# Kernel tuning notes

Hardware: AMD Instinct MI355X
Metric: run time of the kernel (lower is better)

## Reference

```python
import math
import jax, jax.numpy as jnp
from jax import lax
import numpy as np


D_MODEL = 1024
BATCH = 16
SEQ = 4096
DEPTH = 1

HEAD_DIM = 64
A_HEADS = 4
A_VDIM = 2 * HEAD_DIM
B_HEADS = 8
B_KV_HEADS = 2
IDX_HEADS = 8
IDX_DIM = 64
TOPK_MAX = 256
N_BUCKETS = 32
MAX_DISTANCE = 128
D_FF = 2816
CONV_W = 3
Q_BLOCK = 128
EPS = 1e-6
MIX_WIDTH = A_HEADS * A_VDIM + B_HEADS * HEAD_DIM
IN_SIZES = (A_HEADS * 2 * HEAD_DIM, A_HEADS * 2 * HEAD_DIM, A_HEADS * A_VDIM,
            B_HEADS * HEAD_DIM, B_KV_HEADS * HEAD_DIM, B_KV_HEADS * HEAD_DIM,
            IDX_HEADS * IDX_DIM, IDX_DIM, IDX_HEADS)
IN_COLS = sum(IN_SIZES)


def rms_norm(x, g):
    xf = x.astype(jnp.float32)
    y = xf * lax.rsqrt(jnp.mean(xf * xf, axis=-1, keepdims=True) + EPS)
    return (y * g.astype(jnp.float32)).astype(x.dtype)


def t5_bucket(rel):
    n = jnp.maximum(rel, 0)
    max_exact = N_BUCKETS // 2
    nf = jnp.maximum(n, 1).astype(jnp.float32)
    large = max_exact + (jnp.log(nf / max_exact) / math.log(MAX_DISTANCE / max_exact)
                         * (N_BUCKETS - max_exact)).astype(jnp.int32)
    large = jnp.minimum(large, N_BUCKETS - 1)
    return jnp.where(n < max_exact, n, large)


def diff_attention(q, k, v, lam, lam_init, subln_g, bias_a):
    B_, S_, H, _, Dh = q.shape
    E = v.shape[-1]
    nb = S_ // Q_BLOCK
    kpos = jnp.arange(S_)
    scale = Dh ** -0.5

    def block(i):
        start = i * Q_BLOCK
        qb = lax.dynamic_slice_in_dim(q, start, Q_BLOCK, axis=1)
        qpos = start + jnp.arange(Q_BLOCK)
        rel = qpos[:, None] - kpos[None, :]
        bias = jnp.transpose(bias_a[t5_bucket(rel)], (2, 0, 1))
        logits = jnp.einsum('bthcd,bshcd->bhcts', qb, k).astype(jnp.float32) * scale
        logits = logits + bias[None, :, None].astype(jnp.float32)
        logits = jnp.where((rel >= 0)[None, None, None], logits, -jnp.inf)
        p = jax.nn.softmax(logits, axis=-1)
        attn = p[:, :, 0] - lam * p[:, :, 1]
        return jnp.einsum('bhts,bshe->bthe', attn.astype(v.dtype), v)

    out = lax.map(block, jnp.arange(nb))
    out = jnp.moveaxis(out, 0, 1).reshape(B_, S_, H, E)
    out = rms_norm(out, subln_g) * (1.0 - lam_init)
    return out.reshape(B_, S_, H * E)


def dsa_attention(q, k, v, iq, ik, iw, bias_b):
    B_, S_, HB, Dh = q.shape
    G = k.shape[2]
    R = HB // G
    topk = min(TOPK_MAX, S_ // 4)
    nb = S_ // Q_BLOCK
    kpos = jnp.arange(S_)
    scale = Dh ** -0.5

    def block(i):
        start = i * Q_BLOCK
        qb = lax.dynamic_slice_in_dim(q, start, Q_BLOCK, axis=1)
        iqb = lax.dynamic_slice_in_dim(iq, start, Q_BLOCK, axis=1)
        iwb = lax.dynamic_slice_in_dim(iw, start, Q_BLOCK, axis=1)
        qpos = start + jnp.arange(Q_BLOCK)
        causal = qpos[:, None] >= kpos[None, :]
        s_h = jax.nn.relu(jnp.einsum('bthd,bsd->bths', iqb, ik).astype(jnp.float32))
        score = jnp.einsum('bth,bths->bts', iwb.astype(jnp.float32), s_h)
        score = jnp.where(causal[None], score, -jnp.inf)
        _, idx = lax.top_k(score, topk)
        valid = idx <= qpos[None, :, None]
        kg = jax.vmap(lambda a, ix: a[ix])(k, idx)
        vg = jax.vmap(lambda a, ix: a[ix])(v, idx)
        qg = qb.reshape(B_, Q_BLOCK, G, R, Dh)
        logits = jnp.einsum('btgrd,btkgd->btgrk', qg, kg).astype(jnp.float32) * scale
        bias = bias_b[t5_bucket(qpos[None, :, None] - idx)]
        bias = jnp.transpose(bias.reshape(B_, Q_BLOCK, topk, G, R), (0, 1, 3, 4, 2))
        logits = jnp.where(valid[:, :, None, None, :], logits + bias.astype(jnp.float32), -jnp.inf)
        p = jax.nn.softmax(logits, axis=-1)
        o = jnp.einsum('btgrk,btkgd->btgrd', p.astype(vg.dtype), vg)
        return o.reshape(B_, Q_BLOCK, HB * Dh)

    out = lax.map(block, jnp.arange(nb))
    return jnp.moveaxis(out, 0, 1).reshape(B_, S_, HB * Dh)


def causal_dwconv(u, w, b):
    S_ = u.shape[1]
    up = jnp.pad(u, ((0, 0), (CONV_W - 1, 0), (0, 0)))
    y = b
    for j in range(CONV_W):
        y = y + up[:, j:j + S_] * w[j]
    return y


def setup_inputs(seed: int = 0) -> dict:
    key = jax.random.key(seed)
    ks = jax.random.split(key, 24)
    f32 = jnp.float32

    def nrm(k, shape, s):
        return jax.random.normal(k, shape, f32) * s

    L = DEPTH
    return {
        'x': nrm(ks[0], (BATCH, SEQ, D_MODEL), 1.0),
        'c': nrm(ks[1], (BATCH, D_MODEL), 1.0),
        'w_ada': nrm(ks[2], (L, D_MODEL, 6 * D_MODEL), 0.5 * D_MODEL ** -0.5),
        'b_ada': nrm(ks[3], (L, 6 * D_MODEL), 0.01),
        'g_attn': 1.0 + nrm(ks[4], (L, D_MODEL), 0.01),
        'w_in': nrm(ks[5], (L, D_MODEL, IN_COLS), D_MODEL ** -0.5),
        'q_norm_a': 1.0 + nrm(ks[6], (L, HEAD_DIM), 0.01),
        'k_norm_a': 1.0 + nrm(ks[7], (L, HEAD_DIM), 0.01),
        'q_norm_b': 1.0 + nrm(ks[8], (L, HEAD_DIM), 0.01),
        'k_norm_b': 1.0 + nrm(ks[9], (L, HEAD_DIM), 0.01),
        'lam_vecs': nrm(ks[10], (L, 4, HEAD_DIM), 0.1),
        'subln_a': 1.0 + nrm(ks[11], (L, A_VDIM), 0.01),
        'w_out': nrm(ks[12], (L, MIX_WIDTH, D_MODEL), MIX_WIDTH ** -0.5),
        'g_ffn': 1.0 + nrm(ks[13], (L, D_MODEL), 0.01),
        'w_up': nrm(ks[14], (L, D_MODEL, 2 * D_FF), D_MODEL ** -0.5),
        'conv_w': nrm(ks[15], (L, CONV_W, 2 * D_FF), CONV_W ** -0.5),
        'conv_b': nrm(ks[16], (L, 2 * D_FF), 0.01),
        'w_down': nrm(ks[17], (L, D_FF, D_MODEL), D_FF ** -0.5),
        'rel_bias': nrm(ks[18], (N_BUCKETS, A_HEADS + B_HEADS), 0.5),
    }


def reference(x, c, w_ada, b_ada, g_attn, w_in, q_norm_a, k_norm_a, q_norm_b, k_norm_b,
              lam_vecs, subln_a, w_out, g_ffn, w_up, conv_w, conv_b, w_down, rel_bias):
    B_, S_, _ = x.shape
    split_points = [int(v) for v in np.cumsum(IN_SIZES)[:-1]]
    bias_a = rel_bias[:, :A_HEADS]
    bias_b = rel_bias[:, A_HEADS:]
    for l in range(DEPTH):
        lam_init = 0.8 - 0.6 * math.exp(-0.3 * l)
        mod = jax.nn.silu(c) @ w_ada[l] + b_ada[l]
        sh_a, sc_a, gt_a, sh_f, sc_f, gt_f = jnp.split(mod, 6, axis=-1)

        h = rms_norm(x, g_attn[l]) * (1.0 + sc_a[:, None]) + sh_a[:, None]
        proj = h @ w_in[l]
        aq, ak, av, bq, bk, bv, iq, ik, iw = jnp.split(proj, split_points, axis=-1)
        aq = rms_norm(aq.reshape(B_, S_, A_HEADS, 2, HEAD_DIM), q_norm_a[l])
        ak = rms_norm(ak.reshape(B_, S_, A_HEADS, 2, HEAD_DIM), k_norm_a[l])
        av = av.reshape(B_, S_, A_HEADS, A_VDIM)
        bq = rms_norm(bq.reshape(B_, S_, B_HEADS, HEAD_DIM), q_norm_b[l])
        bk = rms_norm(bk.reshape(B_, S_, B_KV_HEADS, HEAD_DIM), k_norm_b[l])
        bv = bv.reshape(B_, S_, B_KV_HEADS, HEAD_DIM)
        iq = iq.reshape(B_, S_, IDX_HEADS, IDX_DIM)
        iw = iw * (IDX_HEADS * IDX_DIM) ** -0.5

        lv = lam_vecs[l].astype(jnp.float32)
        lam = jnp.exp(jnp.sum(lv[0] * lv[1])) - jnp.exp(jnp.sum(lv[2] * lv[3])) + lam_init

        o_a = diff_attention(aq, ak, av, lam, lam_init, subln_a[l], bias_a)
        o_b = dsa_attention(bq, bk, bv, iq, ik, iw, bias_b)
        mixed = jnp.concatenate([o_a, o_b], axis=-1) @ w_out[l]
        x = x + gt_a[:, None] * mixed

        h = rms_norm(x, g_ffn[l]) * (1.0 + sc_f[:, None]) + sh_f[:, None]
        u = causal_dwconv(h @ w_up[l], conv_w[l], conv_b[l])
        u_gate, u_val = jnp.split(u, 2, axis=-1)
        y = (jax.nn.silu(u_gate) * u_val) @ w_down[l]
        x = x + gt_f[:, None] * y
    return x
```

## Files before the change

### kernel.hip

```cpp
#include <hip/hip_runtime.h>
#include <hip/hip_cooperative_groups.h>
#include <cstdio>
#include <cstdint>
#include <cmath>
namespace cg = cooperative_groups;

namespace pg8 {
#define PG8_LAS __attribute__((address_space(3)))
typedef unsigned short bf16_t;
typedef short bf16x8 __attribute__((ext_vector_type(8)));
typedef float f32x4 __attribute__((ext_vector_type(4)));
typedef unsigned u32x4 __attribute__((ext_vector_type(4)));
constexpr int BM = 256, BK = 64, HALF = 128, HTB = HALF * BK * 2  , STAGE_BYTES = 8 * HTB, NXCD = 8, WGM = 8;

__host__ __device__ __forceinline__ int lds_byte(int r, int c) { const int st = (r >> 4) * 2 + (c >> 5), rr = r & 15, cc = c & 31, ob = rr * 64 + cc * 2; return st * 1024 + (ob ^ (((ob >> 9) & 1) << 5)); }
__host__ __device__ __forceinline__ void stage_rc(int b, int& R, int& C) { const int st = b / 1024, sb = b % 1024, swz = sb ^ (((sb >> 9) & 1) << 5); R = (st >> 1) * 16 + swz / 64; C = (st & 1) * 32 + (swz % 64) / 2; }
__host__ __device__ __forceinline__ int perm32(int rho) { const int n = rho >> 4, i = rho & 15; return 8 * (i >> 2) + 4 * n + (i & 3); }

struct Unit { int pm, pn; };
struct Gemm { const bf16_t* A; const bf16_t* Bt; int M, N, K; int a_rows = 256; };

struct StaticOrder {
    int nM, nN, nwg, G, c;
    __host__ __device__ void init(int M, int N, int G_, int c_) { nM = M / BM; nN = N / BM; nwg = nM * nN; G = G_; c = c_; }
// ... 155 lines not shown
};

__device__ __forceinline__ int otid(int wv) { int l; asm volatile("v_mbcnt_lo_u32_b32 %0, -1, 0\n\tv_mbcnt_hi_u32_b32 %0, -1, %0" : "=v"(l)); return wv * 64 + l; }
__device__ __forceinline__ float wave_sum(float v) {
#pragma unroll
    for (int o = 1; o < 64; o <<= 1) v += __shfl_xor(v, o);
    return v;
}
__device__ __forceinline__ float wave_max(float v) {
#pragma unroll
    for (int o = 1; o < 64; o <<= 1) v = fmaxf(v, __shfl_xor(v, o));
    return v;
}
__device__ __forceinline__ unsigned pk_f16(float a, float b) {
    _Float16 x = (_Float16)a, y = (_Float16)b;
    return (unsigned)__builtin_bit_cast(unsigned short, x) | ((unsigned)__builtin_bit_cast(unsigned short, y) << 16);
}
__device__ __forceinline__ int pi32(int m) { const int a = m >> 3, h = (m >> 2) & 1, c = m & 3; return 16 * (a >> 1) + 8 * h + 4 * (a & 1) + c; }
__device__ __forceinline__ int crow(int r, int hi) { return (r & 3) + 8 * (r >> 2) + 4 * hi; }
__device__ __forceinline__ int t5_bucket(int n) {
    if (n < 16) return n;
    return 16 + (n >= 19) + (n >= 21) + (n >= 24) + (n >= 27) + (n >= 31) + (n >= 35) + (n >= 40) + (n >= 46) + (n >= 52) + (n >= 59) + (n >= 67) + (n >= 77) + (n >= 87) + (n >= 99) + (n >= 113);
}
__device__ __forceinline__ s16x4 vtr(const LAS unsigned char* p) {
    return __builtin_bit_cast(s16x4, __builtin_amdgcn_ds_read_tr16_b64_v4i16((LAS s16x4*)p));
}

__device__ __forceinline__ int perm_inv(int n) { return (n & ~255) + 128 * ((n >> 5) & 1) + 32 * ((n >> 6) & 3) + (n & 31); }
__device__ __forceinline__ int perm_up(int n) { const int v = n >= DFF, m = n - (v ? DFF : 0); return (m >> 7) * 256 + 128 * v + (m & 127); }
__device__ __forceinline__ void transpose_tile(const float* W, int K, int N, int nreal, bf16_t* Bt, int k0, int n0, int permute, LAS float* scr, int tid) {
#pragma unroll
    for (int i = 0; i < 8; ++i) { const int kk = (tid >> 6) + 8 * i, nn = tid & 63, n = n0 + nn; scr[kk * 65 + nn] = (n < nreal) ? W[(size_t)(k0 + kk) * N + n] : 0.f; }
    __syncthreads();
    { const int nn = tid >> 3, c = tid & 7, n = n0 + nn, drow = permute == 1 ? perm_inv(n) : (permute == 2 ? perm_up(n) : n); const LAS float* s = scr + (8 * c) * 65 + nn;
      u32x4 o; o.x = cvt_pk_bf16(s[0], s[65]); o.y = cvt_pk_bf16(s[130], s[195]); o.z = cvt_pk_bf16(s[260], s[325]); o.w = cvt_pk_bf16(s[390], s[455]);
      *(u32x4*)(Bt + (size_t)drow * K + k0 + 8 * c) = o; }
    __syncthreads();
}
__device__ __forceinline__ void phase0(const Params& p, LAS unsigned char* lds, int wv) {
    const int tid = otid(wv);
    LAS float* sc = (LAS float*)lds;
    LAS float* scr = (LAS float*)(lds + 65536);
    LAS float* red = (LAS float*)(lds + 65536 + 16640);
    constexpr int I_IN = 16 * 48, I_OUT = 16 * 16, I_UP = 16 * 88, I_DN = 44 * 16, NIT = I_IN + I_OUT + I_UP + I_DN;
    for (int it = blockIdx.x; it < NIT; it += gridDim.x) {
        int r = it;
        if (r < I_IN) { transpose_tile(p.w_in, 1024, NREAL, NREAL, (bf16_t*)(p.ws + WS_WIN), 64 * (r / 48), 64 * (r % 48), 1, scr, tid); continue; } r -= I_IN;
        if (r < I_OUT) { transpose_tile(p.w_out, 1024, 1024, 1024, (bf16_t*)(p.ws + WS_WOUT), 64 * (r / 16), 64 * (r % 16), 0, scr, tid); continue; } r -= I_OUT;
        if (r < I_UP) { transpose_tile(p.w_up, 1024, NUP, NUP, (bf16_t*)(p.ws + WS_WUP), 64 * (r / 88), 64 * (r % 88), 2, scr, tid); continue; } r -= I_UP;
        transpose_tile(p.w_down, DFF, 1024, 1024, (bf16_t*)(p.ws + WS_WDN), 64 * (r / 16), 64 * (r % 16), 0, scr, tid);
    }
    if (blockIdx.x < 192) {
        for (int i = tid; i < 16 * 1024; i += 512) { const float v = p.c[i]; sc[i] = v / (1.f + __expf(-v)); }
        __syncthreads();
        float* mod = (float*)(p.ws + WS_MOD);
        for (int g = blockIdx.x; g < 192; g += gridDim.x) {
            const int kq = tid >> 5, col = tid & 31;
            float acc[16];
#pragma unroll
            for (int b = 0; b < 16; ++b) acc[b] = 0.f;
#pragma unroll 1
            for (int kb = 0; kb < 64; kb += 16) {
                float wv16[16];
#pragma unroll
                for (int i = 0; i < 16; ++i) wv16[i] = p.w_ada[(size_t)(kq * 64 + kb + i) * MODW + g * 32 + col];
#pragma unroll
                for (int i = 0; i < 16; ++i) { const int k = kq * 64 + kb + i;
#pragma unroll
                    for (int b = 0; b < 16; ++b) acc[b] += sc[b * 1024 + k] * wv16[i]; } }
#pragma unroll
            for (int b = 0; b < 16; ++b) red[(kq * 16 + b) * 32 + col] = acc[b];
            __syncthreads();
            { const int b = tid >> 5; float s = p.b_ada[g * 32 + col];
#pragma unroll
              for (int q = 0; q < 16; ++q) s += red[(q * 16 + b) * 32 + col];
              mod[b * MODW + g * 32 + col] = s; }
            __syncthreads();
        }
    }
}

__device__ __forceinline__ void norm_phase(const float* X, const float* gvec, const float* mod, int sc_off, int sh_off, bf16_t* H, int wv) {
    const int tid = otid(wv); const int lane = tid & 63, gw = blockIdx.x * 8 + (tid >> 6), NGW = gridDim.x * 8;
    for (int row = gw; row < MTOK; row += 2 * NGW) {
        const int row2 = row + NGW;
        const bool has2 = row2 < MTOK;
        const f32x4* xr = (const f32x4*)(X + (size_t)row * DM) + lane;
        const f32x4* xr2 = (const f32x4*)(X + (size_t)(has2 ? row2 : row) * DM) + lane;
        f32x4 v[4], w[4]; float ss = 0.f, ss2 = 0.f;
#pragma unroll
        for (int j = 0; j < 4; ++j) { v[j] = xr[64 * j]; w[j] = xr2[64 * j]; }
#pragma unroll
        for (int j = 0; j < 4; ++j) { ss += (v[j].x * v[j].x + v[j].y * v[j].y) + (v[j].z * v[j].z + v[j].w * v[j].w); ss2 += (w[j].x * w[j].x + w[j].y * w[j].y) + (w[j].z * w[j].z + w[j].w * w[j].w); }
        const float rs = 1.0f / sqrtf(wave_sum(ss) * (1.f / DM) + EPS), rs2 = 1.0f / sqrtf(wave_sum(ss2) * (1.f / DM) + EPS);
        const int b = row >> 12, b2 = (has2 ? row2 : row) >> 12;
#pragma unroll
        for (int j = 0; j < 4; ++j) { const int col = (lane + 64 * j) * 4;
            const f32x4 g4 = *(const f32x4*)(gvec + col);
            { const f32x4 s4 = *(const f32x4*)(mod + b * MODW + sc_off + col), h4 = *(const f32x4*)(mod + b * MODW + sh_off + col);
              const f32x4 y = (v[j] * rs) * g4 * (s4 + 1.0f) + h4; u32x2 o; o.x = cvt_pk_bf16(y.x, y.y); o.y = cvt_pk_bf16(y.z, y.w);
              *(u32x2*)(H + (size_t)row * DM + col) = o; }
            if (has2) { const f32x4 s4 = *(const f32x4*)(mod + b2 * MODW + sc_off + col), h4 = *(const f32x4*)(mod + b2 * MODW + sh_off + col);
              const f32x4 y = (w[j] * rs2) * g4 * (s4 + 1.0f) + h4; u32x2 o; o.x = cvt_pk_bf16(y.x, y.y); o.y = cvt_pk_bf16(y.z, y.w);
              *(u32x2*)(H + (size_t)row2 * DM + col) = o; }
        }
    }
}

struct EpiProj {
    static constexpr bool PERM = true, AFTER_DRAIN = false;
    unsigned char* ws; const float *qa, *ka, *qb, *kb;
    __device__ __forceinline__ void operator()(const f32x4 (&acc)[2][2][4][2], const Unit& u, int wr, int wc, int fr, int fq) const {
        const int G = u.pn * 4 + wc;
        if (G >= 46) return;
        int kind = 0, ld = 512, coloff = 0; unsigned char* base = ws; const float* gn = nullptr; float scale = 1.f;
        if (G < 8) { base = ws + WS_AQ; coloff = 64 * G; gn = qa; scale = QSCALE; }
        else if (G < 16) { base = ws + WS_AK; coloff = 64 * (G - 8); gn = ka; }
        else if (G < 24) { base = ws + WS_AV; coloff = 64 * (G - 16); }
        else if (G < 32) { base = ws + WS_BQ; coloff = 64 * (G - 24); gn = qb; scale = QSCALE; }
        else if (G < 34) { base = ws + WS_BK; ld = 128; coloff = 64 * (G - 32); gn = kb; }
        else if (G < 36) { base = ws + WS_BV; ld = 128; coloff = 64 * (G - 34); }
        else if (G < 44) { base = ws + WS_IQ; kind = 1; coloff = 64 * (G - 36); }
        else if (G == 44) { base = ws + WS_IK; kind = 1; ld = 64; }
        else { base = ws + WS_IW; kind = 2; }
        const int row0 = u.pm * 256 + wr * 64 + fr;
        f32x4 gv[2][2];
#pragma unroll
        for (int bj = 0; bj < 2; ++bj)
#pragma unroll
            for (int n = 0; n < 2; ++n) { gv[bj][n] = gn ? *(const f32x4*)(gn + 32 * bj + 8 * fq + 4 * n) : (f32x4){1.f, 1.f, 1.f, 1.f}; gv[bj][n] = gv[bj][n] * scale; }
#pragma unroll
        for (int ai = 0; ai < 2; ++ai)
#pragma unroll
            for (int m = 0; m < 4; ++m) {
                const size_t row = (size_t)(row0 + 128 * ai + 16 * m);
                float rs = 1.f;
                if (gn) { float ss = 0.f;
#pragma unroll
                    for (int bj = 0; bj < 2; ++bj)
#pragma unroll
                        for (int n = 0; n < 2; ++n) { const f32x4 v = acc[ai][bj][m][n]; ss += (v.x * v.x + v.y * v.y) + (v.z * v.z + v.w * v.w); }
                    ss += __shfl_xor(ss, 16); ss += __shfl_xor(ss, 32);
                    rs = __builtin_amdgcn_rsqf(ss * (1.f / 64.f) + EPS); }
                if (kind == 2) { if (fq == 0) { *(f32x4*)((float*)base + row * 8) = acc[ai][0][m][0] * 0.04419417382415922f; *(f32x4*)((float*)base + row * 8 + 4) = acc[ai][0][m][1] * 0.04419417382415922f; } }
                else {
#pragma unroll
                    for (int bj = 0; bj < 2; ++bj) { const f32x4 v0 = acc[ai][bj][m][0] * rs * gv[bj][0], v1 = acc[ai][bj][m][1] * rs * gv[bj][1]; u32x4 w;
                        if (kind == 0) { w.x = cvt_pk_bf16(v0.x, v0.y); w.y = cvt_pk_bf16(v0.z, v0.w); w.z = cvt_pk_bf16(v1.x, v1.y); w.w = cvt_pk_bf16(v1.z, v1.w); }
                        else { w.x = pk_f16(v0.x, v0.y); w.y = pk_f16(v0.z, v0.w); w.z = pk_f16(v1.x, v1.y); w.w = pk_f16(v1.z, v1.w); }
                        *(u32x4*)((bf16_t*)base + row * ld + coloff + 32 * bj + 8 * fq) = w; }
                }
            }
    }
};
struct EpiOut {
    static constexpr bool PERM = true, AFTER_DRAIN = false;
    const float* x; const float* gate; float* out;
    __device__ __forceinline__ void operator()(const f32x4 (&acc)[2][2][4][2], const Unit& u, int wr, int wc, int fr, int fq) const {
        const int row0 = u.pm * 256 + wr * 64 + fr, col0 = u.pn * 256 + wc * 32 + 8 * fq;
#pragma unroll
        for (int ai = 0; ai < 2; ++ai)
#pragma unroll
            for (int m = 0; m < 4; ++m) { const int row = row0 + 128 * ai + 16 * m, b = row >> 12;
#pragma unroll
                for (int bj = 0; bj < 2; ++bj)
#pragma unroll
                    for (int n = 0; n < 2; ++n) { const int col = col0 + 128 * bj + 4 * n; const size_t off = (size_t)row * DM + col;
                        const f32x4 g = *(const f32x4*)(gate + b * MODW + col), xv = *(const f32x4*)(x + off);
                        *(f32x4*)(out + off) = xv + g * acc[ai][bj][m][n]; } }
    }
};
struct EpiUp {
    static constexpr bool PERM = false, AFTER_DRAIN = false;
    bf16_t* U;
    __device__ __forceinline__ void operator()(const f32x4 (&acc)[2][2][4][2], const Unit& u, int wr, int wc, int fr, int fq) const {
        const int row0 = u.pm * 256 + wr * 64 + fr, col0 = u.pn * 256 + wc * 32 + 4 * fq;
#pragma unroll
        for (int ai = 0; ai < 2; ++ai)
#pragma unroll
            for (int m = 0; m < 4; ++m) { const size_t row = (size_t)(row0 + 128 * ai + 16 * m);
#pragma unroll
                for (int bj = 0; bj < 2; ++bj)
#pragma unroll
                    for (int n = 0; n < 2; ++n) { const f32x4 v = acc[ai][bj][m][n]; u32x2 w; w.x = cvt_pk_bf16(v.x, v.y); w.y = cvt_pk_bf16(v.z, v.w);
                        *(u32x2*)(U + row * NUP + col0 + 128 * bj + 16 * n) = w; } }
    }
};
// ... 391 lines not shown
                        { const unsigned k = key[i].y; atomicAdd((unsigned*)&wh[((k & msk) == prefix) ? ((k >> shift) & 255u) : (256u + lane)], 1u); } \
                        { const unsigned k = key[i].z; atomicAdd((unsigned*)&wh[((k & msk) == prefix) ? ((k >> shift) & 255u) : (256u + lane)], 1u); } \
                        { const unsigned k = key[i].w; atomicAdd((unsigned*)&wh[((k & msk) == prefix) ? ((k >> shift) & 255u) : (256u + lane)], 1u); } } \
                    const unsigned c0 = wh[4 * lane], c1 = wh[4 * lane + 1], c2 = wh[4 * lane + 2], c3 = wh[4 * lane + 3]; \
                    const unsigned sl = c0 + c1 + c2 + c3; unsigned suf = sl; \
                    _Pragma("unroll") for (int o = 1; o < 64; o <<= 1) { const unsigned tv = __shfl_down(suf, o); if (lane + o < 64) suf += tv; } \
                    unsigned cum = suf - sl; int fbin = -1; unsigned fabove = 0u, fcnt = 0u; \
                    { if ((int)cum < need && (int)(cum + c3) >= need) { fbin = 4 * lane + 3; fabove = cum; fcnt = c3; } cum += c3; \
                      if ((int)cum < need && (int)(cum + c2) >= need) { fbin = 4 * lane + 2; fabove = cum; fcnt = c2; } cum += c2; \
                      if ((int)cum < need && (int)(cum + c1) >= need) { fbin = 4 * lane + 1; fabove = cum; fcnt = c1; } cum += c1; \
                      if ((int)cum < need && (int)(cum + c0) >= need) { fbin = 4 * lane + 0; fabove = cum; fcnt = c0; } } \
                    const unsigned long long bm = __ballot(fbin >= 0); const int src = __ffsll((long long)bm) - 1; \
                    const int bin = __shfl(fbin, src); const unsigned above = __shfl(fabove, src); cnt = __shfl(fcnt, src); \
                    prefix |= (unsigned)bin << shift; need -= (int)above; \
                    if (pass < 3 && need == (int)cnt) { thr = prefix - 1u; done = true; } \
                } \
                if (!done) { thr = prefix; cut = 4096; \
                    if (need < (int)cnt) {        \
                        const float* srow = SC + (size_t)row * SEQ; int tbase = 0; \
                        for (int j = 0; j * 64 <= tr; ++j) { const int e = 64 * j + lane; const bool eq = (e <= tr) && (ord_key(srow[e]) == thr); \
                            const unsigned long long be = __ballot(eq); \
                            const int tpos = tbase + (int)__builtin_amdgcn_mbcnt_hi((unsigned)(be >> 32), __builtin_amdgcn_mbcnt_lo((unsigned)be, 0u)); \
                            const unsigned long long bh = __ballot(eq && tpos == need - 1); \
                            if (bh) { cut = 64 * j + (__ffsll((long long)bh) - 1); break; } \
                            tbase += __popcll(be); } \
                    } \
                } \
            } \
            LAS unsigned* mw = (LAS unsigned*)(lds + B_MASK) + row * B_MROW; \
            _Pragma("unroll") for (int i = 0; i < 16; ++i) if (256 * i <= q0 + 63) { const int e = 256 * i + 4 * lane; \
                unsigned nib = 0u; \
                nib |= (key[i].x > thr || (key[i].x == thr && e <= cut)) ? 1u : 0u; nib |= (key[i].y > thr || (key[i].y == thr && e + 1 <= cut)) ? 2u : 0u; \
                nib |= (key[i].z > thr || (key[i].z == thr && e + 2 <= cut)) ? 4u : 0u; nib |= (key[i].w > thr || (key[i].w == thr && e + 3 <= cut)) ? 8u : 0u; \
                unsigned v = nib << (4 * (lane & 7)); v |= __shfl_xor(v, 1); v |= __shfl_xor(v, 2); v |= __shfl_xor(v, 4); \
                const int w = 8 * i + (lane >> 3); if ((lane & 7) == 0 && w < nwords) mw[w] = v; } \
        } while (0)
        ROW_LOAD(bufA, wid * 8);
#pragma unroll 1
        for (int rr = 0; rr < 8; rr += 2) {
            ROW_LOAD(bufB, wid * 8 + rr + 1);
            ROW_PROC(bufA, wid * 8 + rr);
            if (rr + 2 < 8) ROW_LOAD(bufA, wid * 8 + rr + 2);
            ROW_PROC(bufB, wid * 8 + rr + 1);
        }
#undef ROW_LOAD
#undef ROW_PROC
#undef OKEY
        }
        __syncthreads();
#pragma unroll 1
        for (int rep3 = 0; rep3 < ((SKIP & 8) ? 0 : REPT); ++rep3) {
        const int tid = otid(wv);
        const int lane = tid & 63, wid = __builtin_amdgcn_readfirstlane(tid >> 6), r32 = lane & 31, hi = lane >> 5; (void)r32; (void)hi; (void)wid;
            LAS float* linv = (LAS float*)(lds + B_LINV) + wid * 64;
            const int qg = wid & 1, hp = wid >> 1, g = hp >> 1;
            const int qpos = q0 + 32 * qg + r32, qw0 = q0 + 32 * qg;
            const unsigned char* Qp0 = BQ + (tokbase + qpos) * 1024 + (2 * hp) * 128 + hi * 16;
            const LAS unsigned* mrow = (const LAS unsigned*)(lds + B_MASK) + (32 * qg + r32) * B_MROW;
            f32x16 O[2][2];
#pragma unroll
            for (int hh = 0; hh < 2; ++hh)
#pragma unroll
                for (int db = 0; db < 2; ++db)
#pragma unroll
                    for (int r = 0; r < 16; ++r) O[hh][db][r] = 0.f;
            float l0 = 0.f, l1 = 0.f;
            u32x4 kreg[2], vreg[2];
            const int srow_ = tid >> 4, sch = tid & 15;
#define B_LOAD(t) do { _Pragma("unroll") for (int i = 0; i < 2; ++i) { const size_t gofs = (tokbase + 64 * (t) + srow_ + 32 * i) * 256 + sch * 16; \
            kreg[i] = *(const u32x4*)(BK + gofs); vreg[i] = *(const u32x4*)(BV + gofs); } } while (0)
#define B_WRITE(st) do { _Pragma("unroll") for (int i = 0; i < 2; ++i) { *(LAS u32x4*)(lds + (st) * A_STG + (srow_ + 32 * i) * A_KROW + sch * 16) = kreg[i]; \
            *(LAS u32x4*)(lds + (st) * A_STG + A_KBUF + (srow_ + 32 * i) * A_VROW + sch * 16) = vreg[i]; } } while (0)
            B_LOAD(0); B_WRITE(0);
            __syncthreads();
#pragma unroll 1
            for (int t = 0; t < NT; ++t) {
                if (t + 1 < NT) B_LOAD(t + 1);
                const int k0 = 64 * t;
                const bool near = (k0 + 63 + 113 > qw0);
                const LAS unsigned char* Kb = lds + (t & 1) * A_STG; const LAS unsigned char* Vb = Kb + A_KBUF;
                unsigned selm;
                { const unsigned w0 = mrow[2 * t] >> (8 * hi), w1 = mrow[2 * t + 1] >> (8 * hi);
                  selm = (w0 & 0xffu) | ((w0 >> 8) & 0xff00u) | ((w1 & 0xffu) << 16) | ((w1 << 8) & 0xff000000u); }
#pragma unroll
                for (int hh = 0; hh < 2; ++hh) {
                    const LAS float* Th = Tb + (2 * hp + hh) * 320;
                    const float cinit = 0.f;
                    bf16x8 qfh[4];
#pragma unroll
                    for (int ds = 0; ds < 4; ++ds) qfh[ds] = *(const bf16x8*)(Qp0 + hh * 128 + 32 * ds);
                    float sacc = 0.f;
#pragma unroll
                    for (int hf = 0; hf < 2; ++hf) {
                        f32x16 s;
#pragma unroll
                        for (int r = 0; r < 16; ++r) s[r] = cinit;
                        const LAS unsigned char* kp = Kb + (32 * hf + pi32(r32)) * A_KROW + g * 128 + hi * 16;
#pragma unroll
                        for (int ds = 0; ds < 4; ++ds) { const bf16x8 kf = *(const LAS bf16x8*)(kp + 32 * ds); s = __builtin_amdgcn_mfma_f32_32x32x16_bf16(kf, qfh[ds], s, 0, 0, 0); }
                        if (!near) {
#pragma unroll
                            for (int r = 0; r < 16; ++r) { const float pv = __builtin_amdgcn_exp2f(s[r]); s[r] = ((selm >> (16 * hf + r)) & 1u) ? pv : 0.f; }
                        } else {
                            int ib = 223 - (qpos - k0 - 8 * hi - 32 * hf); asm volatile("" : "+v"(ib)); const LAS float* tp = Th + ib;
#pragma unroll
                            for (int r = 0; r < 16; ++r) { const float pv = __builtin_amdgcn_exp2f(s[r] + tp[16 * (r >> 3) + (r & 7)]); s[r] = ((selm >> (16 * hf + r)) & 1u) ? pv : 0.f; }
                        }
#pragma unroll
                        for (int r = 0; r < 16; ++r) sacc += s[r];
#pragma unroll
                        for (int jj = 0; jj < 2; ++jj) {
                            const int j = 2 * hf + jj, rb = 8 * jj;
                            u32x4 pw; pw.x = cvt_pk_bf16(s[rb], s[rb + 1]); pw.y = cvt_pk_bf16(s[rb + 2], s[rb + 3]); pw.z = cvt_pk_bf16(s[rb + 4], s[rb + 5]); pw.w = cvt_pk_bf16(s[rb + 6], s[rb + 7]);
                            const bf16x8 pa = __builtin_bit_cast(bf16x8, pw);
                            const LAS unsigned char* vp = Vb + (16 * j + 8 * hi + ((lane & 15) >> 2)) * A_VROW + (g * 64 + 16 * ((lane >> 4) & 1) + 4 * (lane & 3)) * 2;
#pragma unroll
                            for (int db = 0; db < 2; ++db) {
                                const s16x4 lo = vtr(vp + db * 64), hv = vtr(vp + 4 * A_VROW + db * 64);
                                const bf16x8 vf = (bf16x8){lo[0], lo[1], lo[2], lo[3], hv[0], hv[1], hv[2], hv[3]};
                                O[hh][db] = __builtin_amdgcn_mfma_f32_32x32x16_bf16(pa, vf, O[hh][db], 0, 0, 0);
                            }
                        }
                        __builtin_amdgcn_sched_barrier(0);
                    }
                    if (hh == 0) l0 += sacc; else l1 += sacc;
                }
                if (t + 1 < NT) B_WRITE((t + 1) & 1);
                __syncthreads();
            }
#undef B_LOAD
#undef B_WRITE
            l0 += __shfl_xor(l0, 32); l1 += __shfl_xor(l1, 32);
            if (hi == 0) { linv[r32] = 1.0f / l0; linv[32 + r32] = 1.0f / l1; }
#pragma unroll
            for (int hh = 0; hh < 2; ++hh)
#pragma unroll
                for (int r = 0; r < 16; ++r) { const int qr = crow(r, hi); const float f = linv[32 * hh + qr];
                    bf16_t* op = CAT + (tokbase + q0 + 32 * qg + qr) * 1024 + 512 + (2 * hp + hh) * 64 + r32;
#pragma unroll
                    for (int db = 0; db < 2; ++db) op[32 * db] = (bf16_t)(cvt_pk_bf16(O[hh][db][r] * f, 0.f) & 0xffffu); }
            if (REPT > 1) __syncthreads();
        }
        __syncthreads();
    }
}
#ifndef REPG1
#define REPG1 1
#endif
#ifndef REPG2
#define REPG2 1
#endif
#ifndef REPG3
#define REPG3 1
#endif
#ifndef PH
#define PH 255
#endif

#define XB_TMO      128
#define XB_XCNT(j)  (256  + 64 * (j))
#define XB_XSUB(j)  (1280 + 64 * (j))
#define XB_XGEN(j)  (2304 + 64 * (j))
#define XB_TOP      3328
#define XB_TOPGEN   3392
#define XCD_BAR_WORDS 3456
#define XB_SPIN_CAP (1u << 18)

__device__ __forceinline__ unsigned xb_ld(unsigned* p)              { return __hip_atomic_load(p, __ATOMIC_RELAXED, __HIP_MEMORY_SCOPE_AGENT); }
__device__ __forceinline__ unsigned xb_add(unsigned* p, unsigned v) { return __hip_atomic_fetch_add(p, v, __ATOMIC_RELAXED, __HIP_MEMORY_SCOPE_AGENT); }
__device__ __forceinline__ unsigned xb_xcc_id() { return (unsigned)__builtin_amdgcn_s_getreg((3 << 11) | 20) & 0xFu; }
#define XB_SPIN(cond, bar) do { unsigned _sp = 0; while (cond) { __builtin_amdgcn_s_sleep(1); \
    if ((++_sp & 255u) == 0u) { if (xb_ld(&(bar)[XB_TMO])) break; if (_sp > XB_SPIN_CAP) { atomicAdd(&(bar)[XB_TMO], 1u); break; } } } } while (0)

struct XcdBarrier {
    unsigned* bar; unsigned x;
    volatile LAS unsigned* st;
};

__device__ __forceinline__ XcdBarrier xcd_barrier_post(unsigned* bar, volatile LAS unsigned* st) {
    XcdBarrier b; b.bar = bar; b.x = xb_xcc_id(); b.st = st;
    if (threadIdx.x == 0) (void)xb_add(&bar[XB_XCNT(b.x)], 1u);
    return b;
}
__device__ __forceinline__ void xcd_barrier_complete(unsigned* bar, unsigned x, unsigned& nloc, unsigned& nx) {
    const unsigned G = gridDim.x * gridDim.y * gridDim.z;
    unsigned sum, cnt, mine, sp = 0u;
    for (;;) {
        sum = 0u; cnt = 0u; mine = 0u;
#pragma unroll
        for (unsigned j = 0; j < 16; ++j) { const unsigned c = xb_ld(&bar[XB_XCNT(j)]); sum += c; cnt += (c > 0u) ? 1u : 0u; mine = (j == x) ? c : mine; }
        if (sum == G) break;
        __builtin_amdgcn_s_sleep(1);
        if ((++sp & 255u) == 0u) { if (xb_ld(&bar[XB_TMO])) break; if (sp > XB_SPIN_CAP) { atomicAdd(&bar[XB_TMO], 1u); break; } }
    }
    nloc = mine > 0u ? mine : 1u; nx = cnt > 0u ? cnt : 1u;
}

__device__ __forceinline__ void xcd_barrier(const XcdBarrier& b) {
    asm volatile("s_waitcnt vmcnt(0)" ::: "memory");
    __syncthreads();
    if (threadIdx.x == 0) {
        unsigned* bar = b.bar;
        __builtin_amdgcn_s_waitcnt(0);
        unsigned nloc = b.st[0], nx = b.st[1];
        if (nloc == 0u) { xcd_barrier_complete(bar, b.x, nloc, nx); b.st[0] = nloc; b.st[1] = nx; }
        const unsigned old = xb_add(&bar[XB_XSUB(b.x)], 1u);
        const unsigned gen = old / nloc;
        if (old + 1u == (gen + 1u) * nloc) {
            __builtin_amdgcn_fence(__ATOMIC_RELEASE, "agent");
// ... 102 lines not shown
```

Before: 3.607 ms.

## Interleave both heads in sparse attention loop and batch four rows in norm

The DSA attention inner loop now processes both heads of a pair together, so each K and V fragment read from LDS feeds two MFMAs instead of being reloaded per head. The selection mask is folded into the accumulator as a -1e30 initial value, which replaces the per-element select after exp2. The RMS-norm phase loads four rows per wave before reducing, which gives more memory-level parallelism. The cost is higher register pressure from two live score tiles and sixteen row vectors, which may reduce occupancy or cause spills.

```diff
diff --git a/kernel.hip b/kernel.hip
--- a/kernel.hip
+++ b/kernel.hip
@@ -261,27 +261,25 @@
 
 __device__ __forceinline__ void norm_phase(const float* X, const float* gvec, const float* mod, int sc_off, int sh_off, bf16_t* H, int wv) {
     const int tid = otid(wv); const int lane = tid & 63, gw = blockIdx.x * 8 + (tid >> 6), NGW = gridDim.x * 8;
-    for (int row = gw; row < MTOK; row += 2 * NGW) {
-        const int row2 = row + NGW;
-        const bool has2 = row2 < MTOK;
-        const f32x4* xr = (const f32x4*)(X + (size_t)row * DM) + lane;
-        const f32x4* xr2 = (const f32x4*)(X + (size_t)(has2 ? row2 : row) * DM) + lane;
-        f32x4 v[4], w[4]; float ss = 0.f, ss2 = 0.f;
-#pragma unroll
-        for (int j = 0; j < 4; ++j) { v[j] = xr[64 * j]; w[j] = xr2[64 * j]; }
-#pragma unroll
-        for (int j = 0; j < 4; ++j) { ss += (v[j].x * v[j].x + v[j].y * v[j].y) + (v[j].z * v[j].z + v[j].w * v[j].w); ss2 += (w[j].x * w[j].x + w[j].y * w[j].y) + (w[j].z * w[j].z + w[j].w * w[j].w); }
-        const float rs = 1.0f / sqrtf(wave_sum(ss) * (1.f / DM) + EPS), rs2 = 1.0f / sqrtf(wave_sum(ss2) * (1.f / DM) + EPS);
-        const int b = row >> 12, b2 = (has2 ? row2 : row) >> 12;
-#pragma unroll
-        for (int j = 0; j < 4; ++j) { const int col = (lane + 64 * j) * 4;
-            const f32x4 g4 = *(const f32x4*)(gvec + col);
-            { const f32x4 s4 = *(const f32x4*)(mod + b * MODW + sc_off + col), h4 = *(const f32x4*)(mod + b * MODW + sh_off + col);
-              const f32x4 y = (v[j] * rs) * g4 * (s4 + 1.0f) + h4; u32x2 o; o.x = cvt_pk_bf16(y.x, y.y); o.y = cvt_pk_bf16(y.z, y.w);
-              *(u32x2*)(H + (size_t)row * DM + col) = o; }
-            if (has2) { const f32x4 s4 = *(const f32x4*)(mod + b2 * MODW + sc_off + col), h4 = *(const f32x4*)(mod + b2 * MODW + sh_off + col);
-              const f32x4 y = (w[j] * rs2) * g4 * (s4 + 1.0f) + h4; u32x2 o; o.x = cvt_pk_bf16(y.x, y.y); o.y = cvt_pk_bf16(y.z, y.w);
-              *(u32x2*)(H + (size_t)row2 * DM + col) = o; }
+    for (int row0 = gw; row0 < MTOK; row0 += 4 * NGW) {
+        f32x4 v[4][4];
+#pragma unroll
+        for (int q = 0; q < 4; ++q) { const int row = min(row0 + q * NGW, MTOK - 1); const f32x4* xr = (const f32x4*)(X + (size_t)row * DM) + lane;
+#pragma unroll
+            for (int j = 0; j < 4; ++j) v[q][j] = xr[64 * j]; }
+#pragma unroll
+        for (int q = 0; q < 4; ++q) {
+            const int row = row0 + q * NGW;
+            float ss = 0.f;
+#pragma unroll
+            for (int j = 0; j < 4; ++j) ss += (v[q][j].x * v[q][j].x + v[q][j].y * v[q][j].y) + (v[q][j].z * v[q][j].z + v[q][j].w * v[q][j].w);
+            const float rs = 1.0f / sqrtf(wave_sum(ss) * (1.f / DM) + EPS);
+            if (row < MTOK) { const int b = row >> 12;
+#pragma unroll
+                for (int j = 0; j < 4; ++j) { const int col = (lane + 64 * j) * 4;
+                    const f32x4 g4 = *(const f32x4*)(gvec + col), s4 = *(const f32x4*)(mod + b * MODW + sc_off + col), h4 = *(const f32x4*)(mod + b * MODW + sh_off + col);
+                    const f32x4 y = (v[q][j] * rs) * g4 * (s4 + 1.0f) + h4; u32x2 o; o.x = cvt_pk_bf16(y.x, y.y); o.y = cvt_pk_bf16(y.z, y.w);
+                    *(u32x2*)(H + (size_t)row * DM + col) = o; } }
         }
     }
 }
@@ -839,49 +837,51 @@
                 unsigned selm;
                 { const unsigned w0 = mrow[2 * t] >> (8 * hi), w1 = mrow[2 * t + 1] >> (8 * hi);
                   selm = (w0 & 0xffu) | ((w0 >> 8) & 0xff00u) | ((w1 & 0xffu) << 16) | ((w1 << 8) & 0xff000000u); }
-#pragma unroll
-                for (int hh = 0; hh < 2; ++hh) {
-                    const LAS float* Th = Tb + (2 * hp + hh) * 320;
-                    const float cinit = 0.f;
-                    bf16x8 qfh[4];
-#pragma unroll
-                    for (int ds = 0; ds < 4; ++ds) qfh[ds] = *(const bf16x8*)(Qp0 + hh * 128 + 32 * ds);
-                    float sacc = 0.f;
-#pragma unroll
-                    for (int hf = 0; hf < 2; ++hf) {
-                        f32x16 s;
-#pragma unroll
-                        for (int r = 0; r < 16; ++r) s[r] = cinit;
-                        const LAS unsigned char* kp = Kb + (32 * hf + pi32(r32)) * A_KROW + g * 128 + hi * 16;
-#pragma unroll
-                        for (int ds = 0; ds < 4; ++ds) { const bf16x8 kf = *(const LAS bf16x8*)(kp + 32 * ds); s = __builtin_amdgcn_mfma_f32_32x32x16_bf16(kf, qfh[ds], s, 0, 0, 0); }
-                        if (!near) {
-#pragma unroll
-                            for (int r = 0; r < 16; ++r) { const float pv = __builtin_amdgcn_exp2f(s[r]); s[r] = ((selm >> (16 * hf + r)) & 1u) ? pv : 0.f; }
-                        } else {
-                            int ib = 223 - (qpos - k0 - 8 * hi - 32 * hf); asm volatile("" : "+v"(ib)); const LAS float* tp = Th + ib;
-#pragma unroll
-                            for (int r = 0; r < 16; ++r) { const float pv = __builtin_amdgcn_exp2f(s[r] + tp[16 * (r >> 3) + (r & 7)]); s[r] = ((selm >> (16 * hf + r)) & 1u) ? pv : 0.f; }
+                bf16x8 qf2[2][4];
+#pragma unroll
+                for (int hh = 0; hh < 2; ++hh)
+#pragma unroll
+                    for (int ds = 0; ds < 4; ++ds) qf2[hh][ds] = *(const bf16x8*)(Qp0 + hh * 128 + 32 * ds);
+                float sacc0 = 0.f, sacc1 = 0.f;
+#pragma unroll
+                for (int hf = 0; hf < 2; ++hf) {
+                    f32x16 s0, s1;
+#pragma unroll
+                    for (int r = 0; r < 16; ++r) { const float cm = ((selm >> (16 * hf + r)) & 1u) ? 0.f : -1e30f; s0[r] = cm; s1[r] = cm; }
+                    const LAS unsigned char* kp = Kb + (32 * hf + pi32(r32)) * A_KROW + g * 128 + hi * 16;
+#pragma unroll
+                    for (int ds = 0; ds < 4; ++ds) { const bf16x8 kf = *(const LAS bf16x8*)(kp + 32 * ds);
+                        s0 = __builtin_amdgcn_mfma_f32_32x32x16_bf16(kf, qf2[0][ds], s0, 0, 0, 0); s1 = __builtin_amdgcn_mfma_f32_32x32x16_bf16(kf, qf2[1][ds], s1, 0, 0, 0); }
+                    if (!near) {
+#pragma unroll
+                        for (int r = 0; r < 16; ++r) { s0[r] = __builtin_amdgcn_exp2f(s0[r]); s1[r] = __builtin_amdgcn_exp2f(s1[r]); }
+                    } else {
+                        int ib = 223 - (qpos - k0 - 8 * hi - 32 * hf); asm volatile("" : "+v"(ib));
+                        const LAS float* tp0 = Tb + (2 * hp) * 320 + ib; const LAS float* tp1 = tp0 + 320;
+#pragma unroll
+                        for (int r = 0; r < 16; ++r) { s0[r] = __builtin_amdgcn_exp2f(s0[r] + tp0[16 * (r >> 3) + (r & 7)]); s1[r] = __builtin_amdgcn_exp2f(s1[r] + tp1[16 * (r >> 3) + (r & 7)]); }
+                    }
+#pragma unroll
+                    for (int r = 0; r < 16; ++r) { sacc0 += s0[r]; sacc1 += s1[r]; }
+#pragma unroll
+                    for (int jj = 0; jj < 2; ++jj) {
+                        const int j = 2 * hf + jj, rb = 8 * jj;
+                        u32x4 pw0, pw1;
+                        pw0.x = cvt_pk_bf16(s0[rb], s0[rb + 1]); pw0.y = cvt_pk_bf16(s0[rb + 2], s0[rb + 3]); pw0.z = cvt_pk_bf16(s0[rb + 4], s0[rb + 5]); pw0.w = cvt_pk_bf16(s0[rb + 6], s0[rb + 7]);
+                        pw1.x = cvt_pk_bf16(s1[rb], s1[rb + 1]); pw1.y = cvt_pk_bf16(s1[rb + 2], s1[rb + 3]); pw1.z = cvt_pk_bf16(s1[rb + 4], s1[rb + 5]); pw1.w = cvt_pk_bf16(s1[rb + 6], s1[rb + 7]);
+                        const bf16x8 pa0 = __builtin_bit_cast(bf16x8, pw0), pa1 = __builtin_bit_cast(bf16x8, pw1);
+                        const LAS unsigned char* vp = Vb + (16 * j + 8 * hi + ((lane & 15) >> 2)) * A_VROW + (g * 64 + 16 * ((lane >> 4) & 1) + 4 * (lane & 3)) * 2;
+#pragma unroll
+                        for (int db = 0; db < 2; ++db) {
+                            const s16x4 lo = vtr(vp + db * 64), hv = vtr(vp + 4 * A_VROW + db * 64);
+                            const bf16x8 vf = (bf16x8){lo[0], lo[1], lo[2], lo[3], hv[0], hv[1], hv[2], hv[3]};
+                            O[0][db] = __builtin_amdgcn_mfma_f32_32x32x16_bf16(pa0, vf, O[0][db], 0, 0, 0);
+                            O[1][db] = __builtin_amdgcn_mfma_f32_32x32x16_bf16(pa1, vf, O[1][db], 0, 0, 0);
                         }
-#pragma unroll
-                        for (int r = 0; r < 16; ++r) sacc += s[r];
-#pragma unroll
-                        for (int jj = 0; jj < 2; ++jj) {
-                            const int j = 2 * hf + jj, rb = 8 * jj;
-                            u32x4 pw; pw.x = cvt_pk_bf16(s[rb], s[rb + 1]); pw.y = cvt_pk_bf16(s[rb + 2], s[rb + 3]); pw.z = cvt_pk_bf16(s[rb + 4], s[rb + 5]); pw.w = cvt_pk_bf16(s[rb + 6], s[rb + 7]);
-                            const bf16x8 pa = __builtin_bit_cast(bf16x8, pw);
-                            const LAS unsigned char* vp = Vb + (16 * j + 8 * hi + ((lane & 15) >> 2)) * A_VROW + (g * 64 + 16 * ((lane >> 4) & 1) + 4 * (lane & 3)) * 2;
-#pragma unroll
-                            for (int db = 0; db < 2; ++db) {
-                                const s16x4 lo = vtr(vp + db * 64), hv = vtr(vp + 4 * A_VROW + db * 64);
-                                const bf16x8 vf = (bf16x8){lo[0], lo[1], lo[2], lo[3], hv[0], hv[1], hv[2], hv[3]};
-                                O[hh][db] = __builtin_amdgcn_mfma_f32_32x32x16_bf16(pa, vf, O[hh][db], 0, 0, 0);
-                            }
-                        }
-                        __builtin_amdgcn_sched_barrier(0);
                     }
-                    if (hh == 0) l0 += sacc; else l1 += sacc;
+                    __builtin_amdgcn_sched_barrier(0);
                 }
+                l0 += sacc0; l1 += sacc1;
                 if (t + 1 < NT) B_WRITE((t + 1) & 1);
                 __syncthreads();
             }
```

Result: no change. 3.563 ms (-1.2%).
